# Kernel optimization log

Measured on AMD Instinct MI355X. Metric: run time of the kernel, lower is better.

The kernel has to match this reference:

```python
import numpy as np
import jax
import jax.numpy as jnp
from jax import lax


D_MODEL = 2048
BATCH = 4
SEQ = 2048
DEPTH = 1

GLA_HEADS = 4
GLA_DK = D_MODEL // 2
GLA_DV = D_MODEL
GLA_HK = GLA_DK // GLA_HEADS
GLA_HV = GLA_DV // GLA_HEADS
GLA_GATE_RANK = 16
GLA_TAU = 16.0
GLA_CHUNK = 64

NSA_HEADS = 16
NSA_KV_HEADS = 4
NSA_GROUP = NSA_HEADS // NSA_KV_HEADS
NSA_HD = D_MODEL // NSA_HEADS
CMP_STRIDE = 16
CMP_LEN = 2 * CMP_STRIDE
CMP_HIDDEN = 256
SLC_BLOCK = 64
SLC_TOPN = 16
WINDOW = 512
NSA_Q_BLOCK = 32

D_FF = ((8 * D_MODEL // 3 + 255) // 256) * 256

IN_SPLIT_SIZES = (GLA_DK, GLA_DK, GLA_DV, GLA_DV, GLA_GATE_RANK,
                  NSA_HEADS * NSA_HD, 6 * NSA_KV_HEADS * NSA_HD, 3 * NSA_HEADS,
                  2 * D_MODEL)
IN_WIDTH = sum(IN_SPLIT_SIZES)

NEG_INF = -1e30
RMS_EPS = 1e-6


def rms_norm(x, g):
    xf = x.astype(jnp.float32)
    y = xf * lax.rsqrt(jnp.mean(xf * xf, axis=-1, keepdims=True) + RMS_EPS)
    return (y * g.astype(jnp.float32)).astype(x.dtype)


def masked_softmax(s, valid):
    s = jnp.where(valid, s.astype(jnp.float32), NEG_INF)
    return jnp.where(valid, jax.nn.softmax(s, axis=-1), 0.0)


def gla_mixer(q, k, v, r, gate_lr, w_gate, b_gate, norm_g):
    B, S, _ = q.shape
    C = GLA_CHUNK
    n = S // C
    H = GLA_HEADS
    f32 = jnp.float32
    log_a = jax.nn.log_sigmoid((gate_lr @ w_gate + b_gate).astype(f32)) / GLA_TAU

    def heads(t, d):
        return t.astype(f32).reshape(B, n, C, H, d).transpose(0, 3, 1, 2, 4)

    qh = heads(q, GLA_HK) * (GLA_HK ** -0.5)
    kh = heads(k, GLA_HK)
    vh = heads(v, GLA_HV)
    b = jnp.cumsum(heads(log_a, GLA_HK), axis=3)
    b_last = b[:, :, :, -1:]
    q_dec = qh * jnp.exp(b)
    k_dec = kh * jnp.exp(-b)
    k_end = kh * jnp.exp(b_last - b)
    causal = jnp.tril(jnp.ones((C, C), dtype=bool))
    attn = jnp.where(causal, jnp.einsum('bhncd,bhnsd->bhncs', q_dec, k_dec), 0.0)
    o_intra = jnp.einsum('bhncs,bhnse->bhnce', attn, vh)

    def step(state, inp):
        q_c, k_c, v_c, decay = inp
        o = jnp.einsum('bhcd,bhde->bhce', q_c, state)
        state = decay[..., None] * state + jnp.einsum('bhcd,bhce->bhde', k_c, v_c)
        return state, o

    xs = (jnp.moveaxis(q_dec, 2, 0), jnp.moveaxis(k_end, 2, 0), jnp.moveaxis(vh, 2, 0),
          jnp.moveaxis(jnp.exp(b_last[:, :, :, 0]), 2, 0))
    state0 = jnp.zeros((B, H, GLA_HK, GLA_HV), f32)
    _, o_inter = lax.scan(step, state0, xs)
    o = o_intra + jnp.moveaxis(o_inter, 0, 2)
    o = o.transpose(0, 2, 3, 1, 4).reshape(B, S, H, GLA_HV)
    o = rms_norm(o, norm_g) * jax.nn.silu(r.astype(f32).reshape(B, S, H, GLA_HV))
    return o.reshape(B, S, GLA_DV).astype(q.dtype)


def compress_blocks(t, pe, w1, w2):
    b, hk, s, hd = t.shape
    chunks = t.reshape(b, hk, s // CMP_STRIDE, CMP_STRIDE, hd)
    blocks = jnp.concatenate([chunks[:, :, :-1], chunks[:, :, 1:]], axis=3) + pe
    flat = blocks.reshape(b, hk, blocks.shape[2], CMP_LEN * hd)
    return jax.nn.silu(flat @ w1) @ w2


def cmp_to_slc_weights(n_cmp, n_slc):
    c0 = np.arange(n_cmp)[:, None] * CMP_STRIDE
    s0 = np.arange(n_slc)[None, :] * SLC_BLOCK
    ov = np.clip(np.minimum(c0 + CMP_LEN, s0 + SLC_BLOCK) - np.maximum(c0, s0), 0, None)
    return jnp.asarray(ov / CMP_LEN, dtype=jnp.float32)


def nsa_mixer(q, kv, gate_logits, pe_k, w_ck1, w_ck2, pe_v, w_cv1, w_cv2):
    B, S, _ = q.shape
    Hk, G, hd, Q = NSA_KV_HEADS, NSA_GROUP, NSA_HD, NSA_Q_BLOCK
    qh = q.reshape(B, S, Hk, G, hd).transpose(0, 2, 3, 1, 4) * (hd ** -0.5)
    kvh = kv.reshape(B, S, 6, Hk, hd).transpose(2, 0, 3, 1, 4)
    k_c_raw, v_c_raw, k_s, v_s, k_w, v_w = (kvh[i] for i in range(6))
    k_cmp = compress_blocks(k_c_raw, pe_k, w_ck1, w_ck2)
    v_cmp = compress_blocks(v_c_raw, pe_v, w_cv1, w_cv2)
    n_cmp = k_cmp.shape[2]
    n_slc = S // SLC_BLOCK
    top_n = min(SLC_TOPN, n_slc)
    m_cs = cmp_to_slc_weights(n_cmp, n_slc)
    cmp_end = jnp.arange(n_cmp) * CMP_STRIDE + CMP_LEN - 1
    blk = jnp.arange(n_slc)
    k_sb = k_s.reshape(B, Hk, n_slc, SLC_BLOCK, hd)
    v_sb = v_s.reshape(B, Hk, n_slc, SLC_BLOCK, hd)
    pad = ((0, 0), (0, 0), (WINDOW, 0), (0, 0))
    k_wp = jnp.pad(k_w, pad)
    v_wp = jnp.pad(v_w, pad)
    gates = jax.nn.sigmoid(gate_logits.astype(jnp.float32)).reshape(B, S, 3, Hk, G).transpose(2, 0, 3, 4, 1)
    gather = jax.vmap(jax.vmap(lambda blocks, idx: blocks[idx]))

    def block(i):
        start = i * Q
        t = start + jnp.arange(Q)
        qb = lax.dynamic_slice_in_dim(qh, start, Q, axis=3)
        s_c = jnp.einsum('bhgqd,bhcd->bhgqc', qb, k_cmp)
        p_c = masked_softmax(s_c, cmp_end[None, :] <= t[:, None])
        o_c = jnp.einsum('bhgqc,bhcd->bhgqd', p_c, v_cmp)
        imp = jnp.einsum('bhgqc,cn->bhqn', p_c, m_cs)
        cur = t[:, None] // SLC_BLOCK
        forced = (blk[None, :] == 0) | (blk[None, :] == cur) | (blk[None, :] == cur - 1)
        imp = jnp.where(forced, jnp.inf, imp)
        imp = jnp.where(blk[None, :] * SLC_BLOCK <= t[:, None], imp, -jnp.inf)
        _, idx = lax.top_k(imp, top_n)
        k_sel = gather(k_sb, idx)
        v_sel = gather(v_sb, idx)
        pos = idx[..., None] * SLC_BLOCK + jnp.arange(SLC_BLOCK)
        valid_sel = (pos <= t[:, None, None])[:, :, None].reshape(B, Hk, 1, Q, top_n * SLC_BLOCK)
        s_s = jnp.einsum('bhgqd,bhqnkd->bhgqnk', qb, k_sel).reshape(B, Hk, G, Q, top_n * SLC_BLOCK)
        p_s = masked_softmax(s_s, valid_sel)
        o_s = jnp.einsum('bhgqm,bhqmd->bhgqd', p_s, v_sel.reshape(B, Hk, Q, top_n * SLC_BLOCK, hd))
        k_win = lax.dynamic_slice_in_dim(k_wp, start, Q + WINDOW, axis=2)
        v_win = lax.dynamic_slice_in_dim(v_wp, start, Q + WINDOW, axis=2)
        kpos = start - WINDOW + jnp.arange(Q + WINDOW)
        valid_w = (kpos[None, :] <= t[:, None]) & (kpos[None, :] > t[:, None] - WINDOW) & (kpos[None, :] >= 0)
        s_w = jnp.einsum('bhgqd,bhkd->bhgqk', qb, k_win)
        p_w = masked_softmax(s_w, valid_w)
        o_w = jnp.einsum('bhgqk,bhkd->bhgqd', p_w, v_win)
        gb = lax.dynamic_slice_in_dim(gates, start, Q, axis=4)[..., None]
        return gb[0] * o_c + gb[1] * o_s + gb[2] * o_w

    out = lax.map(block, jnp.arange(S // Q))
    out = out.transpose(1, 0, 4, 2, 3, 5).reshape(B, S, NSA_HEADS * hd)
    return out.astype(q.dtype)


def setup_inputs(seed: int = 0) -> dict:
    key = jax.random.key(seed)
    ks = jax.random.split(key, 24)
    L = DEPTH
    f32 = jnp.float32

    def nrm(k, shape, fan_in):
        return jax.random.normal(k, shape, f32) * (fan_in ** -0.5)

    def gain(k, shape):
        return 1.0 + 0.02 * jax.random.normal(k, shape, f32)

    cin = CMP_LEN * NSA_HD
    return {
        'x': jax.random.normal(ks[0], (BATCH, SEQ, D_MODEL), f32),
        'g_mix': gain(ks[1], (L, D_MODEL)),
        'w_in': nrm(ks[2], (L, D_MODEL, IN_WIDTH), D_MODEL),
        'w_gla_gate': nrm(ks[3], (L, GLA_GATE_RANK, GLA_DK), GLA_GATE_RANK),
        'b_gla_gate': 0.1 * jax.random.normal(ks[4], (L, GLA_DK), f32),
        'g_gla_out': gain(ks[5], (L, GLA_HV)),
        'pe_cmp_k': 0.1 * jax.random.normal(ks[6], (L, CMP_LEN, NSA_HD), f32),
        'w_cmp_k1': nrm(ks[7], (L, cin, CMP_HIDDEN), cin),
        'w_cmp_k2': nrm(ks[8], (L, CMP_HIDDEN, NSA_HD), CMP_HIDDEN),
        'pe_cmp_v': 0.1 * jax.random.normal(ks[9], (L, CMP_LEN, NSA_HD), f32),
        'w_cmp_v1': nrm(ks[10], (L, cin, CMP_HIDDEN), cin),
        'w_cmp_v2': nrm(ks[11], (L, CMP_HIDDEN, NSA_HD), CMP_HIDDEN),
        'w_proj_gla': nrm(ks[12], (L, GLA_DV, D_MODEL), GLA_DV),
        'w_proj_nsa': nrm(ks[13], (L, NSA_HEADS * NSA_HD, D_MODEL), NSA_HEADS * NSA_HD),
        'w_out': nrm(ks[14], (L, D_MODEL, D_MODEL), D_MODEL),
        'g_ffn': gain(ks[15], (L, D_MODEL)),
        'w_ffn_gate': nrm(ks[16], (L, D_MODEL, D_FF), D_MODEL),
        'w_ffn_up': nrm(ks[17], (L, D_MODEL, D_FF), D_MODEL),
        'w_ffn_down': nrm(ks[18], (L, D_FF, D_MODEL), D_FF),
        'g_final': gain(ks[19], (D_MODEL,)),
    }


def reference(x, g_mix, w_in, w_gla_gate, b_gla_gate, g_gla_out, pe_cmp_k, w_cmp_k1, w_cmp_k2,
              pe_cmp_v, w_cmp_v1, w_cmp_v2, w_proj_gla, w_proj_nsa, w_out, g_ffn,
              w_ffn_gate, w_ffn_up, w_ffn_down, g_final):
    split_points = [int(v) for v in np.cumsum(IN_SPLIT_SIZES)[:-1]]
    for l in range(DEPTH):
        h = rms_norm(x, g_mix[l])
        z = h @ w_in[l]
        gq, gk, gv, gr, glr, nq, nkv, ngate, mgate = jnp.split(z, split_points, axis=-1)
        o_gla = gla_mixer(gq, gk, gv, gr, glr, w_gla_gate[l], b_gla_gate[l], g_gla_out[l])
        o_nsa = nsa_mixer(nq, nkv, ngate, pe_cmp_k[l], w_cmp_k1[l], w_cmp_k2[l],
                          pe_cmp_v[l], w_cmp_v1[l], w_cmp_v2[l])
        gate_a, gate_b = jnp.split(jax.nn.sigmoid(mgate), 2, axis=-1)
        merged = gate_a * (o_gla @ w_proj_gla[l]) + gate_b * (o_nsa @ w_proj_nsa[l])
        x = x + merged @ w_out[l]
        h = rms_norm(x, g_ffn[l])
        x = x + (jax.nn.silu(h @ w_ffn_gate[l]) * (h @ w_ffn_up[l])) @ w_ffn_down[l]
    return rms_norm(x, g_final)
```

## Files before the change

### kernel.hip

```cpp
#include <hip/hip_runtime.h>
#include <hip/hip_cooperative_groups.h>
#include <cstdio>
#include <cstdint>
namespace cg = cooperative_groups;
#define MK_N_LAUNCHES 1
#define REPEAT_MASK 0
namespace pg8 {
#define PG8_LAS __attribute__((address_space(3)))
typedef unsigned short bf16_t;
typedef short bf16x8 __attribute__((ext_vector_type(8)));
typedef float f32x4 __attribute__((ext_vector_type(4)));
typedef unsigned u32x4 __attribute__((ext_vector_type(4)));
constexpr int BM = 256, BK = 64, HALF = 128, HTB = HALF * BK * 2  , STAGE_BYTES = 8 * HTB, NXCD = 8, WGM = 8;

__host__ __device__ __forceinline__ int lds_byte(int r, int c) { const int st = (r >> 4) * 2 + (c >> 5), rr = r & 15, cc = c & 31, ob = rr * 64 + cc * 2; return st * 1024 + (ob ^ (((ob >> 9) & 1) << 5)); }
__host__ __device__ __forceinline__ void stage_rc(int b, int& R, int& C) { const int st = b / 1024, sb = b % 1024, swz = sb ^ (((sb >> 9) & 1) << 5); R = (st >> 1) * 16 + swz / 64; C = (st & 1) * 32 + (swz % 64) / 2; }
__host__ __device__ __forceinline__ int perm32(int rho) { const int n = rho >> 4, i = rho & 15; return 8 * (i >> 2) + 4 * n + (i & 3); }

struct Unit { int pm, pn; };
struct Gemm { const bf16_t* A; const bf16_t* Bt; int M, N, K; };

struct StaticOrder {
    int nM, nN, nwg, G, c;
    __host__ __device__ void init(int M, int N, int G_, int c_) { nM = M / BM; nN = N / BM; nwg = nM * nN; G = G_; c = c_; }
// ... 181 lines not shown
                for (int m = 0; m < 4; ++m)
#pragma unroll
                    for (int n = 0; n < 2; ++n) acc[a][b][m][n] = (f32x4){0.f, 0.f, 0.f, 0.f};
        cur = nxt; cA = nA; cB = nB; ++ui;
        if constexpr (ALIGN_EPI) { if (wr == 1) PG8_BAR; }
    }
    PG8_WAIT_V(0);
    if constexpr (!ALIGN_EPI) { if (wr == 0) PG8_BAR; }
    PG8_BAR;
    if constexpr (Epi::AFTER_DRAIN) { E.fused(acc, cur, wr, wc, fr, fq, lds, wid, lane); S.done(cur); }
#undef PG8_SA
#undef PG8_SB
#undef PG8_STAGE
#undef PG8_LDA
#undef PG8_LDB
#undef PG8_MMA
#undef PG8_WAIT_V
#undef PG8_WAIT_L
#undef PG8_BAR
#undef PG8_SCHED
}
}

constexpr int NB = 4, SEQ = 2048, DM = 2048, MTOK = NB * SEQ;
constexpr int INW = 15424, DFF = 5632;
constexpr int ZW = 15616;
constexpr int ZGQ = 0, ZGK = 1024, ZGV = 2048, ZGR = 4096, ZNQ = 6144, ZNKV = 8192, ZMG = 11264, ZGLR = 15360, ZNG = 15376;
constexpr float RMS_EPS = 1e-6f;
constexpr size_t MiB = 1u << 20;
constexpr size_t WS_CTL = 0, CTL_ZERO_BYTES = 1 * MiB;
constexpr size_t WS_BIAS1 = 4096;
constexpr size_t WS_WINT = 1 * MiB, WS_WPG = 62 * MiB, WS_WPN = 70 * MiB, WS_WOUT = 78 * MiB, WS_W1T = 86 * MiB, WS_W2T = 90 * MiB;
constexpr size_t WS_KC = 91 * MiB, WS_VCT = 91 * MiB + 512 * 1024, WS_DECAY = 92 * MiB, WS_VTS = 93 * MiB, WS_VTW = 101 * MiB, WS_ATT = 109 * MiB;
constexpr size_t WS_QD = 113 * MiB, WS_KET = 129 * MiB, WS_ON = 113 * MiB  ;
constexpr size_t WS_BUFA = 145 * MiB  , WS_BUFB = 177 * MiB  , WS_Z = 209 * MiB;
constexpr size_t WS_WGU = 209 * MiB, WS_WD = 253 * MiB, WS_ACT = 275 * MiB  ;
constexpr size_t WS_END = 453 * MiB;
constexpr int LDS_BYTES = 147456;

#define LAS __attribute__((address_space(3)))
#define DI __device__ __forceinline__
typedef unsigned short bf16;
typedef unsigned v4u __attribute__((ext_vector_type(4)));
typedef unsigned v2u __attribute__((ext_vector_type(2)));
typedef float f32x4 __attribute__((ext_vector_type(4)));
typedef float f32x16 __attribute__((ext_vector_type(16)));
typedef short bf16x8 __attribute__((ext_vector_type(8)));
typedef float f32x2_t __attribute__((ext_vector_type(2)));
typedef __bf16 bf16x2_t __attribute__((ext_vector_type(2)));
#define MFMA32(a, b, c) __builtin_amdgcn_mfma_f32_32x32x16_bf16((a), (b), (c), 0, 0, 0)
#define MFMA16(a, b, c) __builtin_amdgcn_mfma_f32_16x16x32_bf16((a), (b), (c), 0, 0, 0)
#define LDS_WAIT() asm volatile("s_waitcnt lgkmcnt(0)" ::: "memory")
#define BAR_LDS() do { asm volatile("s_waitcnt lgkmcnt(0)" ::: "memory"); __builtin_amdgcn_s_barrier(); asm volatile("" ::: "memory"); } while (0)

DI unsigned f2bf(float f) { unsigned u = __builtin_bit_cast(unsigned, f); return (u + 0x7fffu + ((u >> 16) & 1u)) >> 16; }
DI unsigned pk2(float lo, float hi) { f32x2_t v = {lo, hi}; bf16x2_t b = __builtin_convertvector(v, bf16x2_t); return __builtin_bit_cast(unsigned, b); }
DI float bf2f(bf16 b) { return __uint_as_float(((unsigned)b) << 16); }
DI float blo(unsigned w) { return __uint_as_float(w << 16); }
DI float bhi(unsigned w) { return __uint_as_float(w & 0xffff0000u); }
DI float sigm(float x) { return 1.0f / (1.0f + __expf(-x)); }
DI float wave_sum(float v) {
#pragma unroll
    for (int o = 1; o < 64; o <<= 1) v += __shfl_xor(v, o);
    return v;
}
DI bf16x8 pack8(float a0, float a1, float a2, float a3, float a4, float a5, float a6, float a7) {
    v4u p; p.x = pk2(a0, a1); p.y = pk2(a2, a3); p.z = pk2(a4, a5); p.w = pk2(a6, a7); return __builtin_bit_cast(bf16x8, p);
}

struct Args {
    const float* in[20]; float* out; unsigned char* ws; int ph_lo, ph_hi;
};
struct Frame {
    LAS unsigned char* lds; int tid, lane, wave, G, bid;
    const float* x; const float* g_mix; const float* w_in; const float* w_gla_gate; const float* b_gla_gate; const float* g_gla_out;
    const float* pe_k; const float* w_ck1; const float* w_ck2; const float* pe_v; const float* w_cv1; const float* w_cv2;
    const float* w_pg; const float* w_pn; const float* w_out; const float* g_ffn; const float* w_fg; const float* w_fu; const float* w_fd; const float* g_final;
    float* out; unsigned char* ws;
};

struct MapId { DI int operator()(int n) const { return n; } };
struct MapOff { int off; DI int operator()(int n) const { return n + off; } };
struct MapWin { DI int operator()(int n) const {
    if (n < 6144) return n; if (n < 6160) return ZGLR + (n - 6144); if (n < 8208) return ZNQ + (n - 6160);
    if (n < 11280) return ZNKV + (n - 8208); if (n < 11328) return ZNG + (n - 11280); return ZMG + (n - 11328); } };
struct MapGU { int up; DI int operator()(int n) const { return (n >> 7) * 256 + up * 128 + (n & 127); } };

template <class Map>
DI void transpose_item(const float* __restrict__ W, int N, bf16* __restrict__ WT, int Kp, LAS float* scr, int item, int lane, const Map map) {
    const int nblk = N / 32, kb = item / nblk, nb = item - kb * nblk, k0 = 64 * kb, n0 = 32 * nb;
#pragma unroll 8
    for (int i = 0; i < 32; ++i) { const int kk = 2 * i + (lane >> 5); scr[kk * 33 + (lane & 31)] = W[(size_t)(k0 + kk) * N + n0 + (lane & 31)]; }
    LDS_WAIT();
    const int c = lane & 7;
#pragma unroll
    for (int j = 0; j < 4; ++j) { const int n = (lane >> 3) + 8 * j; const LAS float* s = scr + (8 * c) * 33 + n;
        v4u o; o.x = pk2(s[0 * 33], s[1 * 33]); o.y = pk2(s[2 * 33], s[3 * 33]); o.z = pk2(s[4 * 33], s[5 * 33]); o.w = pk2(s[6 * 33], s[7 * 33]);
        *(v4u*)(WT + (size_t)map(n0 + n) * Kp + k0 + 8 * c) = o; }
    LDS_WAIT();
}
template <bool TO_BF16>
DI void rms_row(const float* __restrict__ xrow, const float* __restrict__ g, void* orow, int lane) {
    const f32x4* xr = (const f32x4*)xrow + lane; const f32x4* gr = (const f32x4*)g + lane;
    f32x4 v[8]; float s = 0.f;
#pragma unroll
    for (int j = 0; j < 8; ++j) { v[j] = xr[64 * j]; s += (v[j].x * v[j].x + v[j].y * v[j].y) + (v[j].z * v[j].z + v[j].w * v[j].w); }
    const float rs = rsqrtf(wave_sum(s) * (1.f / DM) + RMS_EPS);
#pragma unroll
    for (int j = 0; j < 8; ++j) { const f32x4 gg = gr[64 * j]; const f32x4 o = v[j] * rs * gg;
        if (TO_BF16) { v2u w; w.x = pk2(o.x, o.y); w.y = pk2(o.z, o.w); ((v2u*)orow)[lane + 64 * j] = w; }
        else ((f32x4*)orow)[lane + 64 * j] = o; }
}

DI void p0_prologue(Frame& F) {
    LAS float* scr = (LAS float*)(F.lds + F.wave * 8448);
    const int gw = F.bid * 8 + F.wave, NGW = F.G * 8;
    bf16* WINT = (bf16*)(F.ws + WS_WINT); bf16* WPG = (bf16*)(F.ws + WS_WPG); bf16* WPN = (bf16*)(F.ws + WS_WPN); bf16* WOUT = (bf16*)(F.ws + WS_WOUT);
    bf16* W1T = (bf16*)(F.ws + WS_W1T); bf16* W2T = (bf16*)(F.ws + WS_W2T);
    constexpr int I_IN = (DM / 64) * (INW / 32), I_P = (DM / 64) * (DM / 32), I_C1 = (4096 / 64) * (256 / 32), I_C2 = (256 / 64) * (128 / 32);
    constexpr int NITEMS = I_IN + 3 * I_P + 2 * I_C1 + 2 * I_C2;
    for (int it = gw; it < NITEMS; it += NGW) {
        int r = it;
        if (r < I_IN) { transpose_item(F.w_in, INW, WINT, DM, scr, r, F.lane, MapWin{}); continue; } r -= I_IN;
        if (r < I_P) { transpose_item(F.w_pg, DM, WPG, DM, scr, r, F.lane, MapId{}); continue; } r -= I_P;
        if (r < I_P) { transpose_item(F.w_pn, DM, WPN, DM, scr, r, F.lane, MapId{}); continue; } r -= I_P;
        if (r < I_P) { transpose_item(F.w_out, DM, WOUT, DM, scr, r, F.lane, MapId{}); continue; } r -= I_P;
        if (r < I_C1) { transpose_item(F.w_ck1, 256, W1T, 4096, scr, r, F.lane, MapId{}); continue; } r -= I_C1;
        if (r < I_C1) { transpose_item(F.w_cv1, 256, W1T, 4096, scr, r, F.lane, MapOff{256}); continue; } r -= I_C1;
        if (r < I_C2) { transpose_item(F.w_ck2, 128, W2T, 256, scr, r, F.lane, MapId{}); continue; } r -= I_C2;
        transpose_item(F.w_cv2, 128, W2T, 256, scr, r, F.lane, MapOff{128});
    }
    bf16* H = (bf16*)(F.ws + WS_BUFA);
    for (int m = gw; m < MTOK; m += NGW) rms_row<true>(F.x + (size_t)m * DM, F.g_mix, H + (size_t)m * DM, F.lane);
    float* bias1 = (float*)(F.ws + WS_BIAS1);
    for (int it = gw; it < 128; it += NGW) {
        const int which = it >> 6, kc = it & 63; const float* pe = which ? F.pe_v : F.pe_k; const float* w1 = which ? F.w_cv1 : F.w_ck1;
        float a[4] = {0.f, 0.f, 0.f, 0.f};
        for (int kk = kc * 64; kk < kc * 64 + 64; ++kk) { const float p = pe[kk];
#pragma unroll
            for (int q = 0; q < 4; ++q) a[q] += p * w1[(size_t)kk * 256 + F.lane + 64 * q]; }
#pragma unroll
        for (int q = 0; q < 4; ++q) atomicAdd(bias1 + which * 256 + F.lane + 64 * q, a[q]);
    }
}
DI void p7_norm_ffnw(Frame& F) {
    LAS float* scr = (LAS float*)(F.lds + F.wave * 8448);
    const int gw = F.bid * 8 + F.wave, NGW = F.G * 8;
    bf16* WGU = (bf16*)(F.ws + WS_WGU); bf16* WD = (bf16*)(F.ws + WS_WD);
    constexpr int I_G = (DM / 64) * (DFF / 32), I_D = (DFF / 64) * (DM / 32);
    for (int it = gw; it < 2 * I_G + I_D; it += NGW) {
        int r = it;
        if (r < I_G) { transpose_item(F.w_fg, DFF, WGU, DM, scr, r, F.lane, MapGU{0}); continue; } r -= I_G;
        if (r < I_G) { transpose_item(F.w_fu, DFF, WGU, DM, scr, r, F.lane, MapGU{1}); continue; } r -= I_G;
        transpose_item(F.w_fd, DM, WD, DFF, scr, r, F.lane, MapId{});
    }
    bf16* H2 = (bf16*)(F.ws + WS_BUFB);
    for (int m = gw; m < MTOK; m += NGW) rms_row<true>(F.out + (size_t)m * DM, F.g_ffn, H2 + (size_t)m * DM, F.lane);
}
DI void p10_final(Frame& F) {
    const int gw = F.bid * 8 + F.wave, NGW = F.G * 8;
    for (int m = gw; m < MTOK; m += NGW) rms_row<false>(F.out + (size_t)m * DM, F.g_final, F.out + (size_t)m * DM, F.lane);
}

DI void g1_item(Frame& F, int item) {
    const bf16* Z = (const bf16*)(F.ws + WS_Z);
    bf16* QD = (bf16*)(F.ws + WS_QD); bf16* KET = (bf16*)(F.ws + WS_KET); bf16* ATT = (bf16*)(F.ws + WS_ATT); float* DECAY = (float*)(F.ws + WS_DECAY);
    const int bh = item >> 5, c = item & 31, b = bh >> 2, h = bh & 3;
    const size_t t0 = (size_t)b * SEQ + c * 64;
// ... 92 lines not shown
        }
    }
    __syncthreads();
}
DI void vt_item(Frame& F, int item) {
    const bf16* Z = (const bf16*)(F.ws + WS_Z);
    const int dhalf = item & 1, tile = (item >> 1) & 31, hk = (item >> 6) & 3, b = (item >> 8) & 3, which = item >> 10;
    bf16* VT = (bf16*)(F.ws + (which ? WS_VTW : WS_VTS));
    LAS bf16* scr = (LAS bf16*)(F.lds + F.wave * 8448);
    const int lane = F.lane;
    const bf16* src = Z + ((size_t)b * SEQ + tile * 64) * ZW + ZNKV + (3 + 2 * which) * 512 + hk * 128 + dhalf * 64;
#pragma unroll
    for (int p = 0; p < 8; ++p) { const int tok = 8 * p + (lane >> 3), d8 = (lane & 7) * 8; const v4u v = *(const v4u*)(src + (size_t)tok * ZW + d8);
        LAS unsigned* dst = (LAS unsigned*)(scr + tok * 66 + d8); dst[0] = v.x; dst[1] = v.y; dst[2] = v.z; dst[3] = v.w; }
    LDS_WAIT();
#pragma unroll
    for (int p = 0; p < 8; ++p) { const int d = 8 * p + (lane >> 3), t8 = (lane & 7) * 8; unsigned short e[8];
#pragma unroll
        for (int q = 0; q < 8; ++q) e[q] = scr[(t8 + q) * 66 + d];
        v4u o; o.x = e[0] | ((unsigned)e[1] << 16); o.y = e[2] | ((unsigned)e[3] << 16); o.z = e[4] | ((unsigned)e[5] << 16); o.w = e[6] | ((unsigned)e[7] << 16);
        *(v4u*)(VT + (((size_t)b * 4 + hk) * 128 + dhalf * 64 + d) * SEQ + tile * 64 + t8) = o; }
    LDS_WAIT();
}
DI void p2_prep(Frame& F) {
    if (F.G == 256) {
        if (F.bid < 128) { n1_item(F, F.bid); g1_item(F, F.bid); }
        else { for (int k = 0; k < 3; ++k) g1_item(F, 128 + (F.bid - 128) * 3 + k); }
    } else { for (int it = F.bid; it < 128 + 512; it += F.G) { if (it < 128) n1_item(F, it); else g1_item(F, it - 128); } }
    __syncthreads();
    const int gw = F.bid * 8 + F.wave, NGW = F.G * 8;
    for (int it = gw; it < 2048; it += NGW) vt_item(F, it);
}

DI void g2_item(Frame& F, int item) {
    const bf16* Z = (const bf16*)(F.ws + WS_Z);
    const bf16* QD = (const bf16*)(F.ws + WS_QD); const bf16* KET = (const bf16*)(F.ws + WS_KET); const bf16* ATT = (const bf16*)(F.ws + WS_ATT); const float* DECAY = (const float*)(F.ws + WS_DECAY);
    float* O = F.out;
    const int bh = item >> 4, js = item & 15, b = bh >> 2, h = bh & 3;
    LAS bf16* ST = (LAS bf16*)(F.lds);
    LAS bf16* VT = (LAS bf16*)(F.lds + 16896);
    const int tid = F.tid, w = F.wave, fr = F.lane & 15, fq = F.lane >> 4, mt = w >> 1, nt = w & 1;
    for (int e = tid; e < 4224; e += 512) ((LAS unsigned*)ST)[e] = 0u;
    f32x4 Sacc[2][2];
#pragma unroll
    for (int a = 0; a < 2; ++a)
#pragma unroll
        for (int c2 = 0; c2 < 2; ++c2) Sacc[a][c2] = (f32x4){0.f, 0.f, 0.f, 0.f};
    const int vtok = tid >> 3, vd4 = (tid & 7) * 4;
    const size_t vcol = ZGV + h * 512 + 32 * js;
    v2u vv_n; bf16x8 aatt_n[2], aqd_n[8], aket_n[2][2]; f32x4 dec_n[2];
#define G2_LOAD(cc) do { const size_t itemc_ = (size_t)bh * 32 + (cc), t0_ = (size_t)b * SEQ + (cc) * 64; \
        vv_n = *(const v2u*)(Z + (t0_ + vtok) * ZW + vcol + vd4); \
        _Pragma("unroll") for (int s = 0; s < 2; ++s) aatt_n[s] = *(const bf16x8*)(ATT + itemc_ * 4096 + (16 * mt + fr) * 64 + 32 * s + 8 * fq); \
        _Pragma("unroll") for (int s = 0; s < 8; ++s) aqd_n[s] = *(const bf16x8*)(QD + (t0_ + 16 * mt + fr) * 1024 + h * 256 + 32 * s + 8 * fq); \
        _Pragma("unroll") for (int mi = 0; mi < 2; ++mi) { \
            _Pragma("unroll") for (int s = 0; s < 2; ++s) aket_n[mi][s] = *(const bf16x8*)(KET + (itemc_ * 256 + 32 * w + 16 * mi + fr) * 64 + 32 * s + 8 * fq); \
            dec_n[mi] = *(const f32x4*)(DECAY + itemc_ * 256 + 32 * w + 16 * mi + 4 * fq); } } while (0)
    G2_LOAD(0);
    for (int c = 0; c < 32; ++c) {
        const size_t t0 = (size_t)b * SEQ + c * 64;
        const v2u vv = vv_n;
        bf16x8 aatt[2], aqd[8], aket[2][2]; f32x4 dec[2];
#pragma unroll
        for (int s = 0; s < 2; ++s) aatt[s] = aatt_n[s];
#pragma unroll
        for (int s = 0; s < 8; ++s) aqd[s] = aqd_n[s];
#pragma unroll
        for (int mi = 0; mi < 2; ++mi) { aket[mi][0] = aket_n[mi][0]; aket[mi][1] = aket_n[mi][1]; dec[mi] = dec_n[mi]; }
        if (c + 1 < 32) G2_LOAD(c + 1);
        VT[(vd4 + 0) * 72 + vtok] = (bf16)(vv.x & 0xffffu); VT[(vd4 + 1) * 72 + vtok] = (bf16)(vv.x >> 16);
        VT[(vd4 + 2) * 72 + vtok] = (bf16)(vv.y & 0xffffu); VT[(vd4 + 3) * 72 + vtok] = (bf16)(vv.y >> 16);
        BAR_LDS();
        f32x4 o = {0.f, 0.f, 0.f, 0.f};
#pragma unroll
        for (int s = 0; s < 2; ++s) { const bf16x8 bb = *(const LAS bf16x8*)(VT + (16 * nt + fr) * 72 + 32 * s + 8 * fq); o = MFMA16(aatt[s], bb, o); }
#pragma unroll
        for (int s = 0; s < 8; ++s) { const bf16x8 bb = *(const LAS bf16x8*)(ST + (16 * nt + fr) * 264 + 32 * s + 8 * fq); o = MFMA16(aqd[s], bb, o); }
#pragma unroll
        for (int jj = 0; jj < 4; ++jj) O[(t0 + 16 * mt + 4 * fq + jj) * 2048 + h * 512 + 32 * js + 16 * nt + fr] = o[jj];
#pragma unroll
        for (int mi = 0; mi < 2; ++mi)
#pragma unroll
            for (int ni = 0; ni < 2; ++ni) { f32x4 a = Sacc[mi][ni] * dec[mi];
#pragma unroll
                for (int s = 0; s < 2; ++s) { const bf16x8 bb = *(const LAS bf16x8*)(VT + (16 * ni + fr) * 72 + 32 * s + 8 * fq); a = MFMA16(aket[mi][s], bb, a); }
                Sacc[mi][ni] = a; }
        BAR_LDS();
#pragma unroll
        for (int mi = 0; mi < 2; ++mi)
#pragma unroll
            for (int ni = 0; ni < 2; ++ni) { v2u wv; wv.x = pk2(Sacc[mi][ni][0], Sacc[mi][ni][1]); wv.y = pk2(Sacc[mi][ni][2], Sacc[mi][ni][3]);
                *(LAS v2u*)(ST + (16 * ni + fr) * 264 + 32 * w + 16 * mi + 4 * fq) = wv; }
    }
    BAR_LDS();
}
#undef G2_LOAD
DI void p3_scan(Frame& F) { for (int it = F.bid; it < 256; it += F.G) g2_item(F, it); }

DI void gla_out_row(Frame& F, int rowh) {
    const bf16* Z = (const bf16*)(F.ws + WS_Z); bf16* OG = (bf16*)(F.ws + WS_BUFB);
    const int t = rowh >> 2, h = rowh & 3, lane = F.lane;
    const f32x4* op = (const f32x4*)(F.out + (size_t)t * 2048 + h * 512) + lane;
    const f32x4 a = op[0], bq = op[64];
    float s = (a.x * a.x + a.y * a.y) + (a.z * a.z + a.w * a.w) + (bq.x * bq.x + bq.y * bq.y) + (bq.z * bq.z + bq.w * bq.w);
    const float rs = rsqrtf(wave_sum(s) * (1.f / 512.f) + RMS_EPS);
#pragma unroll
    for (int q = 0; q < 2; ++q) { const f32x4 v = q ? bq : a; const f32x4 g = ((const f32x4*)F.g_gla_out)[lane + 64 * q];
        const v2u rw = *(const v2u*)(Z + (size_t)t * ZW + ZGR + h * 512 + 4 * lane + 256 * q);
        const float r0 = blo(rw.x), r1 = bhi(rw.x), r2 = blo(rw.y), r3 = bhi(rw.y);
        v2u w; w.x = pk2(v.x * rs * g.x * (r0 * sigm(r0)), v.y * rs * g.y * (r1 * sigm(r1))); w.y = pk2(v.z * rs * g.z * (r2 * sigm(r2)), v.w * rs * g.w * (r3 * sigm(r3)));
        *(v2u*)(OG + (size_t)t * 2048 + h * 512 + 4 * lane + 256 * q) = w; }
}
DI int pi_key(int r) { return (r & ~12) | ((r & 4) << 1) | ((r & 8) >> 1); }

constexpr int KB_PITCH = 272, VB_PITCH = 144, KB_BYTES = 64 * KB_PITCH, KV_BUF = KB_BYTES + 128 * VB_PITCH;
constexpr int NSA_X = 2 * KV_BUF;
constexpr int NSA_IMPR = KV_BUF  , NSA_MSK = NSA_X + 69632, NSA_END = NSA_MSK + 256;
static_assert(NSA_END <= LDS_BYTES, "NSA LDS map");
struct TileRegs { v4u k[2], v[2]; };
DI void tile_gload(TileRegs& R, const bf16* kg, size_t kpitch, const bf16* vg, size_t vpitch, int tid) {
#pragma unroll
    for (int j = 0; j < 2; ++j) { const int c = tid + 512 * j;
        R.k[j] = *(const v4u*)(kg + (size_t)(c >> 4) * kpitch + (c & 15) * 8); R.v[j] = *(const v4u*)(vg + (size_t)(c >> 3) * vpitch + (c & 7) * 8); }
}
DI void tile_sstore(const TileRegs& R, LAS unsigned char* buf, int tid) {
#pragma unroll
    for (int j = 0; j < 2; ++j) { const int c = tid + 512 * j;
        *(LAS v4u*)(buf + (c >> 4) * KB_PITCH + (c & 15) * 16) = R.k[j]; *(LAS v4u*)(buf + KB_BYTES + (c >> 3) * VB_PITCH + (c & 7) * 16) = R.v[j]; }
}
DI void qk_lds(f32x16& x0, f32x16& x1, const LAS unsigned char* kb, const bf16x8 (&qf)[8]) {
// ... 147 lines not shown
#pragma unroll
                for (int i2 = 0; i2 < 16; i2 += 2) { LAS unsigned* ap = oacc_l + (dt * 8 + (i2 >> 1)) * 64; const unsigned pw = *ap;
                    *ap = pk2(blo(pw) + f * o[dt][i2], bhi(pw) + f * o[dt][i2 + 1]); o[dt][i2] = 0.f; o[dt][i2 + 1] = 0.f; }
            m = -1e30f; l = 0.f;
        }
        const bool win = i >= nsel; const int n = win ? wlo + (i - nsel) : i;
        LAS unsigned char* bufc = (i & 1) ? buf1 : buf0;
        f32x16 x0, x1; qk_lds(x0, x1, bufc + kboff, qf);
        const bool rowok = win ? true : (((mymask >> n) & 1u) != 0u);
        if (n == qt || (win && n == qt - 8)) {
            const int lim = t - 64 * n, lo_lim = win ? lim - 512 : -100000;
#pragma unroll
            for (int i2 = 0; i2 < 16; ++i2) { const int kk = 16 * (i2 >> 3) + 8 * hh + (i2 & 7);
                x0[i2] = (kk <= lim && kk > lo_lim) ? x0[i2] : -INFINITY; x1[i2] = (kk + 32 <= lim && kk + 32 > lo_lim) ? x1[i2] : -INFINITY; }
        }
        softmax_step(x0, x1, m, l, o, rowok, CS);
        pv_lds(o, x0, x1, bufc + vboff);
        if (i + 1 < ntile) tile_sstore(R, (i & 1) ? buf0 : buf1, tid);
        BAR_LDS();
    }
    {
        l += __shfl_xor(l, 32);
        const float f = l > 0.f ? gate_w / l : 0.f;
        bf16* op = ON + trow * 2048 + head * 128 + 4 * hh;
#pragma unroll
        for (int dt = 0; dt < 4; ++dt)
#pragma unroll
            for (int a4 = 0; a4 < 4; ++a4) { const unsigned p0 = oacc_l[(dt * 8 + 2 * a4) * 64], p1 = oacc_l[(dt * 8 + 2 * a4 + 1) * 64];
                v2u wv; wv.x = pk2(blo(p0) + f * o[dt][4 * a4], bhi(p0) + f * o[dt][4 * a4 + 1]); wv.y = pk2(blo(p1) + f * o[dt][4 * a4 + 2], bhi(p1) + f * o[dt][4 * a4 + 3]);
                *(v2u*)(op + 32 * dt + 8 * a4) = wv; }
    }
    BAR_LDS();
}
DI void p4_nsa(Frame& F) {
    const int gw = F.bid * 8 + F.wave, NGW = F.G * 8;
    for (int rh = gw; rh < MTOK * 4; rh += NGW) gla_out_row(F, rh);
    __syncthreads();
    for (int it = F.bid; it < 256; it += F.G) {
        const int bhk = it >> 4, q = it & 15;
#pragma unroll 1
        for (int k2 = 0; k2 < 2; ++k2) nsa_item(F, bhk * 32 + (k2 ? q : 31 - q));
    }
}

#define XB_TMO      128
#define XB_XCNT(j)  (256  + 64 * (j))
#define XB_XSUB(j)  (1280 + 64 * (j))
#define XB_XGEN(j)  (2304 + 64 * (j))
#define XB_TOP      3328
#define XB_TOPGEN   3392
#define XCD_BAR_WORDS 3456
#define XB_SPIN_CAP (1u << 18)

__device__ __forceinline__ unsigned xb_ld(unsigned* p)              { return __hip_atomic_load(p, __ATOMIC_RELAXED, __HIP_MEMORY_SCOPE_AGENT); }
__device__ __forceinline__ unsigned xb_add(unsigned* p, unsigned v) { return __hip_atomic_fetch_add(p, v, __ATOMIC_RELAXED, __HIP_MEMORY_SCOPE_AGENT); }
__device__ __forceinline__ unsigned xb_xcc_id() { return (unsigned)__builtin_amdgcn_s_getreg((3 << 11) | 20) & 0xFu; }
#define XB_SPIN(cond, bar) do { unsigned _sp = 0; while (cond) { __builtin_amdgcn_s_sleep(1); \
    if ((++_sp & 255u) == 0u) { if (xb_ld(&(bar)[XB_TMO])) break; if (_sp > XB_SPIN_CAP) { atomicAdd(&(bar)[XB_TMO], 1u); break; } } } } while (0)
struct XcdBarrier {
    unsigned* bar; unsigned x;
    volatile LAS unsigned* st;
};

__device__ __forceinline__ XcdBarrier xcd_barrier_post(unsigned* bar, volatile LAS unsigned* st) {
    XcdBarrier b; b.bar = bar; b.x = xb_xcc_id(); b.st = st;
    if (threadIdx.x == 0) (void)xb_add(&bar[XB_XCNT(b.x)], 1u);
    return b;
}
__device__ __forceinline__ void xcd_barrier_complete(unsigned* bar, unsigned x, unsigned& nloc, unsigned& nx) {
    const unsigned G = gridDim.x * gridDim.y * gridDim.z;
    unsigned sum, cnt, mine, sp = 0u;
    for (;;) {
        sum = 0u; cnt = 0u; mine = 0u;
#pragma unroll
        for (unsigned j = 0; j < 16; ++j) { const unsigned c = xb_ld(&bar[XB_XCNT(j)]); sum += c; cnt += (c > 0u) ? 1u : 0u; mine = (j == x) ? c : mine; }
// ... 27 lines not shown
        } else {
            XB_SPIN(xb_ld(&bar[XB_XGEN(b.x)]) == gen, bar);
            __builtin_amdgcn_fence(__ATOMIC_ACQUIRE, "agent");
            asm volatile("s_waitcnt vmcnt(0)" ::: "memory");
        }
    }
    __syncthreads();
}

#ifndef MK_N_LAUNCHES
#define MK_N_LAUNCHES 1
#endif
constexpr int N_PHASES = 11;
__global__ void __launch_bounds__(512, 2) hybrid_fwd(Args args) {
    extern __shared__ __attribute__((aligned(16))) unsigned char lds_raw[];
    Frame F;
    F.lds = (LAS unsigned char*)lds_raw;
    F.tid = threadIdx.x; F.lane = F.tid & 63; F.wave = __builtin_amdgcn_readfirstlane(F.tid >> 6); F.G = gridDim.x; F.bid = blockIdx.x;
    F.x = args.in[0]; F.g_mix = args.in[1]; F.w_in = args.in[2]; F.w_gla_gate = args.in[3]; F.b_gla_gate = args.in[4]; F.g_gla_out = args.in[5];
    F.pe_k = args.in[6]; F.w_ck1 = args.in[7]; F.w_ck2 = args.in[8]; F.pe_v = args.in[9]; F.w_cv1 = args.in[10]; F.w_cv2 = args.in[11];
    F.w_pg = args.in[12]; F.w_pn = args.in[13]; F.w_out = args.in[14]; F.g_ffn = args.in[15]; F.w_fg = args.in[16]; F.w_fu = args.in[17]; F.w_fd = args.in[18]; F.g_final = args.in[19];
    F.out = args.out; F.ws = args.ws;
    const int lo = args.ph_lo, hi = args.ph_hi;
    volatile LAS unsigned* bst = (volatile LAS unsigned*)(F.lds + LDS_BYTES - 64);
    if (F.tid < 16) bst[F.tid] = 0u;
    __syncthreads();
    XcdBarrier xbar = xcd_barrier_post((unsigned*)(F.ws + WS_CTL + 65536), bst);
    if (lo < 0) cg::this_grid().sync();
    typedef pg8::bf16_t pb;
#ifndef PH_MASK
#define PH_MASK 0x7ff
#endif
#define IN(k) (((PH_MASK >> (k)) & 1) && lo <= (k) && (k) < hi)
#define SEAM(k) do { if (IN(k) && IN((k) + 1)) xcd_barrier(xbar); } while (0)
    if (IN(0)) { p0_prologue(F); } SEAM(0);
    if (IN(1)) {
        pg8::Gemm g{(const pb*)(F.ws + WS_BUFA), (const pb*)(F.ws + WS_WINT), MTOK, ZW, DM}; pg8::StaticOrder S; S.init(MTOK, ZW, F.G, F.bid);
        pg8::EpiBf16Plain E{(pb*)(F.ws + WS_Z), ZW};
        pg8::gemm_phase<pg8::EpiBf16Plain, pg8::StaticOrder, true, true>(F.lds, g, S, E);
    } SEAM(1);
#ifndef REPEAT_MASK
#define REPEAT_MASK 0
#endif
#define NREP(k) (1 + ((REPEAT_MASK >> (k)) & 1))
    if (IN(2)) { for (int rep = 0; rep < NREP(2); ++rep) p2_prep(F); } SEAM(2);
    if (IN(3)) { for (int rep = 0; rep < NREP(3); ++rep) p3_scan(F); } SEAM(3);
    if (IN(4)) { for (int rep = 0; rep < NREP(4); ++rep) p4_nsa(F); } SEAM(4);
    if (IN(5)) {
        { pg8::Gemm g{(const pb*)(F.ws + WS_BUFB), (const pb*)(F.ws + WS_WPG), MTOK, DM, DM}; pg8::StaticOrder S; S.init(MTOK, DM, F.G, F.bid);
          pg8::EpiGate<false> E{(pb*)(F.ws + WS_BUFA), (const pb*)(F.ws + WS_Z) + ZMG, DM, ZW};
          pg8::gemm_phase<pg8::EpiGate<false>, pg8::StaticOrder, true, true>(F.lds, g, S, E); }
        { pg8::Gemm g{(const pb*)(F.ws + WS_ON), (const pb*)(F.ws + WS_WPN), MTOK, DM, DM}; pg8::StaticOrder S; S.init(MTOK, DM, F.G, F.bid);
          pg8::EpiGate<true> E{(pb*)(F.ws + WS_BUFA), (const pb*)(F.ws + WS_Z) + ZMG + 2048, DM, ZW};
          pg8::gemm_phase<pg8::EpiGate<true>, pg8::StaticOrder, true, true>(F.lds, g, S, E); }
    } SEAM(5);
    if (IN(6)) {
        pg8::Gemm g{(const pb*)(F.ws + WS_BUFA), (const pb*)(F.ws + WS_WOUT), MTOK, DM, DM}; pg8::StaticOrder S; S.init(MTOK, DM, F.G, F.bid);
        pg8::EpiResF32 E{F.x, F.out, DM};
        pg8::gemm_phase<pg8::EpiResF32, pg8::StaticOrder, true, true>(F.lds, g, S, E);
    } SEAM(6);
    if (IN(7)) { for (int rep = 0; rep < NREP(7); ++rep) p7_norm_ffnw(F); } SEAM(7);
    if (IN(8)) {
        pg8::Gemm g{(const pb*)(F.ws + WS_BUFB), (const pb*)(F.ws + WS_WGU), MTOK, 2 * DFF, DM}; pg8::StaticOrder S; S.init(MTOK, 2 * DFF, F.G, F.bid);
        pg8::EpiSwiGLU E{(pb*)(F.ws + WS_ACT), DFF};
        pg8::gemm_phase<pg8::EpiSwiGLU, pg8::StaticOrder, true, true>(F.lds, g, S, E);
    } SEAM(8);
    if (IN(9)) {
        pg8::Gemm g{(const pb*)(F.ws + WS_ACT), (const pb*)(F.ws + WS_WD), MTOK, DM, DFF}; pg8::StaticOrder S; S.init(MTOK, DM, F.G, F.bid);
        pg8::EpiResF32 E{F.out, F.out, DM};
        pg8::gemm_phase<pg8::EpiResF32, pg8::StaticOrder, true, true>(F.lds, g, S, E);
    } SEAM(9);
    if (IN(10)) { p10_final(F); }
#undef IN
#undef SEAM
}

extern "C" void kernel_launch(void* const* d_in, const int* in_sizes, int n_in, void* d_out, int out_size, void* d_ws, size_t ws_size, hipStream_t stream) {
    static int grid = 0;
    if (grid == 0) {
        if (n_in != 20 || in_sizes[0] != MTOK * DM || out_size != MTOK * DM || ws_size < WS_END) {
            fprintf(stderr, "kernel_launch: unexpected shapes (n_in %d, in0 %d, out %d, ws %zu < %zu); nothing launched\n", n_in, n_in > 0 ? in_sizes[0] : -1, out_size, ws_size, (size_t)WS_END); grid = -1; return; }
        int dev = 0, cus = 0, per_cu = 0;
        if (hipGetDevice(&dev) != hipSuccess || hipDeviceGetAttribute(&cus, hipDeviceAttributeMultiprocessorCount, dev) != hipSuccess) { grid = -1; return; }
        if (hipFuncSetAttribute((const void*)hybrid_fwd, hipFuncAttributeMaxDynamicSharedMemorySize, LDS_BYTES) != hipSuccess) { fprintf(stderr, "kernel_launch: hipFuncSetAttribute failed\n"); grid = -1; return; }
        if (hipOccupancyMaxActiveBlocksPerMultiprocessor(&per_cu, (const void*)hybrid_fwd, 512, LDS_BYTES) != hipSuccess || per_cu < 1) { fprintf(stderr, "kernel_launch: occupancy query says %d blocks per CU\n", per_cu); per_cu = 1; }
        (void)hipGetLastError();
        grid = cus * (per_cu > 1 ? 1 : per_cu);
    }
    if (grid < 0) return;
    (void)hipMemsetAsync((char*)d_ws + WS_CTL, 0, CTL_ZERO_BYTES, stream);
    Args a{};
    for (int i = 0; i < 20; ++i) a.in[i] = (const float*)d_in[i];
    a.out = (float*)d_out; a.ws = (unsigned char*)d_ws;
#if MK_N_LAUNCHES == 1
    a.ph_lo = 0; a.ph_hi = N_PHASES;
// ... 8 lines not shown
```

Before: 1.755 ms.

## Merge GLA scan with NSA attention phase using dynamic work queue

Fuses the GLA chunk scan and the NSA attention into one phase. The scan now processes 64 value columns per item (128 items), and the remaining blocks pull NSA items from an atomic work queue in reverse order. The GLA output-norm rows move to their own later phase, and workspace buffers are reassigned (NSA output moved to BUFA, the merged buffer moved to the old ON slot) so the two producers can coexist. Also defers the scan's global output stores by one chunk to overlap them with the next loads, and batches weight-transpose loads in registers. This adds atomic queue overhead and higher register pressure in the scan.

```diff
diff --git a/kernel.hip b/kernel.hip
--- a/kernel.hip
+++ b/kernel.hip
@@ -237,8 +237,8 @@
 constexpr size_t WS_BIAS1 = 4096;
 constexpr size_t WS_WINT = 1 * MiB, WS_WPG = 62 * MiB, WS_WPN = 70 * MiB, WS_WOUT = 78 * MiB, WS_W1T = 86 * MiB, WS_W2T = 90 * MiB;
 constexpr size_t WS_KC = 91 * MiB, WS_VCT = 91 * MiB + 512 * 1024, WS_DECAY = 92 * MiB, WS_VTS = 93 * MiB, WS_VTW = 101 * MiB, WS_ATT = 109 * MiB;
-constexpr size_t WS_QD = 113 * MiB, WS_KET = 129 * MiB, WS_ON = 113 * MiB  ;
-constexpr size_t WS_BUFA = 145 * MiB  , WS_BUFB = 177 * MiB  , WS_Z = 209 * MiB;
+constexpr size_t WS_QD = 113 * MiB, WS_KET = 129 * MiB, WS_MERGED = 113 * MiB  ;
+constexpr size_t WS_BUFA = 145 * MiB  , WS_ON = 145 * MiB, WS_BUFB = 177 * MiB  , WS_Z = 209 * MiB;
 constexpr size_t WS_WGU = 209 * MiB, WS_WD = 253 * MiB, WS_ACT = 275 * MiB  ;
 constexpr size_t WS_END = 453 * MiB;
 constexpr int LDS_BYTES = 147456;
@@ -294,8 +294,11 @@
 template <class Map>
 DI void transpose_item(const float* __restrict__ W, int N, bf16* __restrict__ WT, int Kp, LAS float* scr, int item, int lane, const Map map) {
     const int nblk = N / 32, kb = item / nblk, nb = item - kb * nblk, k0 = 64 * kb, n0 = 32 * nb;
-#pragma unroll 8
-    for (int i = 0; i < 32; ++i) { const int kk = 2 * i + (lane >> 5); scr[kk * 33 + (lane & 31)] = W[(size_t)(k0 + kk) * N + n0 + (lane & 31)]; }
+    float tv[32];
+#pragma unroll
+    for (int i = 0; i < 32; ++i) { const int kk = 2 * i + (lane >> 5); tv[i] = W[(size_t)(k0 + kk) * N + n0 + (lane & 31)]; }
+#pragma unroll
+    for (int i = 0; i < 32; ++i) { const int kk = 2 * i + (lane >> 5); scr[kk * 33 + (lane & 31)] = tv[i]; }
     LDS_WAIT();
     const int c = lane & 7;
 #pragma unroll
@@ -317,7 +320,7 @@
         else ((f32x4*)orow)[lane + 64 * j] = o; }
 }
 
-DI void p0_prologue(Frame& F) {
+DI void p0_prologue(Frame& F, bool with_bias) {
     LAS float* scr = (LAS float*)(F.lds + F.wave * 8448);
     const int gw = F.bid * 8 + F.wave, NGW = F.G * 8;
     bf16* WINT = (bf16*)(F.ws + WS_WINT); bf16* WPG = (bf16*)(F.ws + WS_WPG); bf16* WPN = (bf16*)(F.ws + WS_WPN); bf16* WOUT = (bf16*)(F.ws + WS_WOUT);
@@ -338,7 +341,7 @@
     bf16* H = (bf16*)(F.ws + WS_BUFA);
     for (int m = gw; m < MTOK; m += NGW) rms_row<true>(F.x + (size_t)m * DM, F.g_mix, H + (size_t)m * DM, F.lane);
     float* bias1 = (float*)(F.ws + WS_BIAS1);
-    for (int it = gw; it < 128; it += NGW) {
+    if (with_bias) for (int it = gw; it < 128; it += NGW) {
         const int which = it >> 6, kc = it & 63; const float* pe = which ? F.pe_v : F.pe_k; const float* w1 = which ? F.w_cv1 : F.w_ck1;
         float a[4] = {0.f, 0.f, 0.f, 0.f};
         for (int kk = kc * 64; kk < kc * 64 + 64; ++kk) { const float p = pe[kk];
@@ -497,34 +500,41 @@
     for (int it = gw; it < 2048; it += NGW) vt_item(F, it);
 }
 
+template <int NT>
 DI void g2_item(Frame& F, int item) {
+    constexpr int DV = 32 * NT, NJ = 16 / NT, ST_BYTES = DV * 264 * 2;
     const bf16* Z = (const bf16*)(F.ws + WS_Z);
     const bf16* QD = (const bf16*)(F.ws + WS_QD); const bf16* KET = (const bf16*)(F.ws + WS_KET); const bf16* ATT = (const bf16*)(F.ws + WS_ATT); const float* DECAY = (const float*)(F.ws + WS_DECAY);
     float* O = F.out;
-    const int bh = item >> 4, js = item & 15, b = bh >> 2, h = bh & 3;
+    const int bh = item / NJ, js = item % NJ, b = bh >> 2, h = bh & 3;
     LAS bf16* ST = (LAS bf16*)(F.lds);
-    LAS bf16* VT = (LAS bf16*)(F.lds + 16896);
-    const int tid = F.tid, w = F.wave, fr = F.lane & 15, fq = F.lane >> 4, mt = w >> 1, nt = w & 1;
-    for (int e = tid; e < 4224; e += 512) ((LAS unsigned*)ST)[e] = 0u;
-    f32x4 Sacc[2][2];
+    LAS bf16* VT = (LAS bf16*)(F.lds + ST_BYTES);
+    const int tid = F.tid, w = F.wave, fr = F.lane & 15, fq = F.lane >> 4, mt = w >> 1, nt0 = (w & 1) * NT;
+    for (int e = tid; e < ST_BYTES / 4; e += 512) ((LAS unsigned*)ST)[e] = 0u;
+    f32x4 Sacc[2][2 * NT];
 #pragma unroll
     for (int a = 0; a < 2; ++a)
 #pragma unroll
-        for (int c2 = 0; c2 < 2; ++c2) Sacc[a][c2] = (f32x4){0.f, 0.f, 0.f, 0.f};
-    const int vtok = tid >> 3, vd4 = (tid & 7) * 4;
-    const size_t vcol = ZGV + h * 512 + 32 * js;
-    v2u vv_n; bf16x8 aatt_n[2], aqd_n[8], aket_n[2][2]; f32x4 dec_n[2];
+        for (int c2 = 0; c2 < 2 * NT; ++c2) Sacc[a][c2] = (f32x4){0.f, 0.f, 0.f, 0.f};
+    const int vtok = tid >> 3, vd4 = (tid & 7) * 4 * NT;
+    const size_t vcol = ZGV + h * 512 + DV * js;
+    v2u vv_n[NT]; bf16x8 aatt_n[2], aqd_n[8], aket_n[2][2]; f32x4 dec_n[2];
 #define G2_LOAD(cc) do { const size_t itemc_ = (size_t)bh * 32 + (cc), t0_ = (size_t)b * SEQ + (cc) * 64; \
-        vv_n = *(const v2u*)(Z + (t0_ + vtok) * ZW + vcol + vd4); \
+        _Pragma("unroll") for (int q = 0; q < NT; ++q) vv_n[q] = *(const v2u*)(Z + (t0_ + vtok) * ZW + vcol + vd4 + 4 * q); \
         _Pragma("unroll") for (int s = 0; s < 2; ++s) aatt_n[s] = *(const bf16x8*)(ATT + itemc_ * 4096 + (16 * mt + fr) * 64 + 32 * s + 8 * fq); \
         _Pragma("unroll") for (int s = 0; s < 8; ++s) aqd_n[s] = *(const bf16x8*)(QD + (t0_ + 16 * mt + fr) * 1024 + h * 256 + 32 * s + 8 * fq); \
         _Pragma("unroll") for (int mi = 0; mi < 2; ++mi) { \
             _Pragma("unroll") for (int s = 0; s < 2; ++s) aket_n[mi][s] = *(const bf16x8*)(KET + (itemc_ * 256 + 32 * w + 16 * mi + fr) * 64 + 32 * s + 8 * fq); \
             dec_n[mi] = *(const f32x4*)(DECAY + itemc_ * 256 + 32 * w + 16 * mi + 4 * fq); } } while (0)
     G2_LOAD(0);
+    f32x4 o_prev[NT];
+#pragma unroll
+    for (int q = 0; q < NT; ++q) o_prev[q] = (f32x4){0.f, 0.f, 0.f, 0.f};
     for (int c = 0; c < 32; ++c) {
         const size_t t0 = (size_t)b * SEQ + c * 64;
-        const v2u vv = vv_n;
+        v2u vv[NT];
+#pragma unroll
+        for (int q = 0; q < NT; ++q) vv[q] = vv_n[q];
         bf16x8 aatt[2], aqd[8], aket[2][2]; f32x4 dec[2];
 #pragma unroll
         for (int s = 0; s < 2; ++s) aatt[s] = aatt_n[s];
@@ -532,21 +542,28 @@
         for (int s = 0; s < 8; ++s) aqd[s] = aqd_n[s];
 #pragma unroll
         for (int mi = 0; mi < 2; ++mi) { aket[mi][0] = aket_n[mi][0]; aket[mi][1] = aket_n[mi][1]; dec[mi] = dec_n[mi]; }
+        if (c > 0) {
+#pragma unroll
+            for (int q = 0; q < NT; ++q)
+#pragma unroll
+                for (int jj = 0; jj < 4; ++jj) O[(t0 - 64 + 16 * mt + 4 * fq + jj) * 2048 + h * 512 + DV * js + 16 * (nt0 + q) + fr] = o_prev[q][jj]; }
         if (c + 1 < 32) G2_LOAD(c + 1);
-        VT[(vd4 + 0) * 72 + vtok] = (bf16)(vv.x & 0xffffu); VT[(vd4 + 1) * 72 + vtok] = (bf16)(vv.x >> 16);
-        VT[(vd4 + 2) * 72 + vtok] = (bf16)(vv.y & 0xffffu); VT[(vd4 + 3) * 72 + vtok] = (bf16)(vv.y >> 16);
+#pragma unroll
+        for (int q = 0; q < NT; ++q) {
+            VT[(vd4 + 4 * q + 0) * 72 + vtok] = (bf16)(vv[q].x & 0xffffu); VT[(vd4 + 4 * q + 1) * 72 + vtok] = (bf16)(vv[q].x >> 16);
+            VT[(vd4 + 4 * q + 2) * 72 + vtok] = (bf16)(vv[q].y & 0xffffu); VT[(vd4 + 4 * q + 3) * 72 + vtok] = (bf16)(vv[q].y >> 16); }
         BAR_LDS();
-        f32x4 o = {0.f, 0.f, 0.f, 0.f};
-#pragma unroll
-        for (int s = 0; s < 2; ++s) { const bf16x8 bb = *(const LAS bf16x8*)(VT + (16 * nt + fr) * 72 + 32 * s + 8 * fq); o = MFMA16(aatt[s], bb, o); }
-#pragma unroll
-        for (int s = 0; s < 8; ++s) { const bf16x8 bb = *(const LAS bf16x8*)(ST + (16 * nt + fr) * 264 + 32 * s + 8 * fq); o = MFMA16(aqd[s], bb, o); }
-#pragma unroll
-        for (int jj = 0; jj < 4; ++jj) O[(t0 + 16 * mt + 4 * fq + jj) * 2048 + h * 512 + 32 * js + 16 * nt + fr] = o[jj];
+#pragma unroll
+        for (int q = 0; q < NT; ++q) { const int nt = nt0 + q; f32x4 o = {0.f, 0.f, 0.f, 0.f};
+#pragma unroll
+            for (int s = 0; s < 2; ++s) { const bf16x8 bb = *(const LAS bf16x8*)(VT + (16 * nt + fr) * 72 + 32 * s + 8 * fq); o = MFMA16(aatt[s], bb, o); }
+#pragma unroll
+            for (int s = 0; s < 8; ++s) { const bf16x8 bb = *(const LAS bf16x8*)(ST + (16 * nt + fr) * 264 + 32 * s + 8 * fq); o = MFMA16(aqd[s], bb, o); }
+            o_prev[q] = o; }
 #pragma unroll
         for (int mi = 0; mi < 2; ++mi)
 #pragma unroll
-            for (int ni = 0; ni < 2; ++ni) { f32x4 a = Sacc[mi][ni] * dec[mi];
+            for (int ni = 0; ni < 2 * NT; ++ni) { f32x4 a = Sacc[mi][ni] * dec[mi];
 #pragma unroll
                 for (int s = 0; s < 2; ++s) { const bf16x8 bb = *(const LAS bf16x8*)(VT + (16 * ni + fr) * 72 + 32 * s + 8 * fq); a = MFMA16(aket[mi][s], bb, a); }
                 Sacc[mi][ni] = a; }
@@ -554,13 +571,17 @@
 #pragma unroll
         for (int mi = 0; mi < 2; ++mi)
 #pragma unroll
-            for (int ni = 0; ni < 2; ++ni) { v2u wv; wv.x = pk2(Sacc[mi][ni][0], Sacc[mi][ni][1]); wv.y = pk2(Sacc[mi][ni][2], Sacc[mi][ni][3]);
+            for (int ni = 0; ni < 2 * NT; ++ni) { v2u wv; wv.x = pk2(Sacc[mi][ni][0], Sacc[mi][ni][1]); wv.y = pk2(Sacc[mi][ni][2], Sacc[mi][ni][3]);
                 *(LAS v2u*)(ST + (16 * ni + fr) * 264 + 32 * w + 16 * mi + 4 * fq) = wv; }
     }
+    { const size_t t0 = (size_t)b * SEQ + 31 * 64;
+#pragma unroll
+      for (int q = 0; q < NT; ++q)
+#pragma unroll
+          for (int jj = 0; jj < 4; ++jj) O[(t0 + 16 * mt + 4 * fq + jj) * 2048 + h * 512 + DV * js + 16 * (nt0 + q) + fr] = o_prev[q][jj]; }
     BAR_LDS();
 }
 #undef G2_LOAD
-DI void p3_scan(Frame& F) { for (int it = F.bid; it < 256; it += F.G) g2_item(F, it); }
 
 DI void gla_out_row(Frame& F, int rowh) {
     const bf16* Z = (const bf16*)(F.ws + WS_Z); bf16* OG = (bf16*)(F.ws + WS_BUFB);
@@ -774,15 +795,21 @@
     }
     BAR_LDS();
 }
-DI void p4_nsa(Frame& F) {
+DI int queue_next(Frame& F, unsigned* ctr) {
+    LAS int* slot = (LAS int*)(F.lds + LDS_BYTES - 128);
+    if (F.tid == 0) *slot = (int)atomicAdd(ctr, 1u);
+    BAR_LDS(); const int v = *slot; BAR_LDS();
+    return v;
+}
+DI void p3_scan_nsa(Frame& F) {
+    for (int it = F.bid; it < 128; it += F.G) g2_item<2>(F, it);
+    unsigned* ctr = (unsigned*)(F.ws + WS_CTL + 8192);
+#pragma unroll 1
+    for (;;) { const int it = queue_next(F, ctr); if (it >= 512) break; nsa_item(F, (it & 15) * 32 + (31 - (it >> 4))); }
+}
+DI void p4_gla_out(Frame& F) {
     const int gw = F.bid * 8 + F.wave, NGW = F.G * 8;
     for (int rh = gw; rh < MTOK * 4; rh += NGW) gla_out_row(F, rh);
-    __syncthreads();
-    for (int it = F.bid; it < 256; it += F.G) {
-        const int bhk = it >> 4, q = it & 15;
-#pragma unroll 1
-        for (int k2 = 0; k2 < 2; ++k2) nsa_item(F, bhk * 32 + (k2 ? q : 31 - q));
-    }
 }
 
 #define XB_TMO      128
@@ -876,35 +903,35 @@
 #define PH_MASK 0x7ff
 #endif
 #define IN(k) (((PH_MASK >> (k)) & 1) && lo <= (k) && (k) < hi)
+#ifndef REPEAT_MASK
+#define REPEAT_MASK 0
+#endif
+#define NREP(k) (1 + ((REPEAT_MASK >> (k)) & 1))
 #define SEAM(k) do { if (IN(k) && IN((k) + 1)) xcd_barrier(xbar); } while (0)
-    if (IN(0)) { p0_prologue(F); } SEAM(0);
-    if (IN(1)) {
+    if (IN(0)) { for (int rep = 0; rep < NREP(0); ++rep) p0_prologue(F, rep == 0); } SEAM(0);
+    if (IN(1)) for (int rep = 0; rep < NREP(1); ++rep) {
         pg8::Gemm g{(const pb*)(F.ws + WS_BUFA), (const pb*)(F.ws + WS_WINT), MTOK, ZW, DM}; pg8::StaticOrder S; S.init(MTOK, ZW, F.G, F.bid);
         pg8::EpiBf16Plain E{(pb*)(F.ws + WS_Z), ZW};
         pg8::gemm_phase<pg8::EpiBf16Plain, pg8::StaticOrder, true, true>(F.lds, g, S, E);
     } SEAM(1);
-#ifndef REPEAT_MASK
-#define REPEAT_MASK 0
-#endif
-#define NREP(k) (1 + ((REPEAT_MASK >> (k)) & 1))
     if (IN(2)) { for (int rep = 0; rep < NREP(2); ++rep) p2_prep(F); } SEAM(2);
-    if (IN(3)) { for (int rep = 0; rep < NREP(3); ++rep) p3_scan(F); } SEAM(3);
-    if (IN(4)) { for (int rep = 0; rep < NREP(4); ++rep) p4_nsa(F); } SEAM(4);
+    if (IN(3)) { p3_scan_nsa(F); } SEAM(3);
+    if (IN(4)) { p4_gla_out(F); } SEAM(4);
     if (IN(5)) {
         { pg8::Gemm g{(const pb*)(F.ws + WS_BUFB), (const pb*)(F.ws + WS_WPG), MTOK, DM, DM}; pg8::StaticOrder S; S.init(MTOK, DM, F.G, F.bid);
-          pg8::EpiGate<false> E{(pb*)(F.ws + WS_BUFA), (const pb*)(F.ws + WS_Z) + ZMG, DM, ZW};
+          pg8::EpiGate<false> E{(pb*)(F.ws + WS_MERGED), (const pb*)(F.ws + WS_Z) + ZMG, DM, ZW};
           pg8::gemm_phase<pg8::EpiGate<false>, pg8::StaticOrder, true, true>(F.lds, g, S, E); }
         { pg8::Gemm g{(const pb*)(F.ws + WS_ON), (const pb*)(F.ws + WS_WPN), MTOK, DM, DM}; pg8::StaticOrder S; S.init(MTOK, DM, F.G, F.bid);
-          pg8::EpiGate<true> E{(pb*)(F.ws + WS_BUFA), (const pb*)(F.ws + WS_Z) + ZMG + 2048, DM, ZW};
+          pg8::EpiGate<true> E{(pb*)(F.ws + WS_MERGED), (const pb*)(F.ws + WS_Z) + ZMG + 2048, DM, ZW};
           pg8::gemm_phase<pg8::EpiGate<true>, pg8::StaticOrder, true, true>(F.lds, g, S, E); }
     } SEAM(5);
     if (IN(6)) {
-        pg8::Gemm g{(const pb*)(F.ws + WS_BUFA), (const pb*)(F.ws + WS_WOUT), MTOK, DM, DM}; pg8::StaticOrder S; S.init(MTOK, DM, F.G, F.bid);
+        pg8::Gemm g{(const pb*)(F.ws + WS_MERGED), (const pb*)(F.ws + WS_WOUT), MTOK, DM, DM}; pg8::StaticOrder S; S.init(MTOK, DM, F.G, F.bid);
         pg8::EpiResF32 E{F.x, F.out, DM};
         pg8::gemm_phase<pg8::EpiResF32, pg8::StaticOrder, true, true>(F.lds, g, S, E);
     } SEAM(6);
     if (IN(7)) { for (int rep = 0; rep < NREP(7); ++rep) p7_norm_ffnw(F); } SEAM(7);
-    if (IN(8)) {
+    if (IN(8)) for (int rep = 0; rep < NREP(8); ++rep) {
         pg8::Gemm g{(const pb*)(F.ws + WS_BUFB), (const pb*)(F.ws + WS_WGU), MTOK, 2 * DFF, DM}; pg8::StaticOrder S; S.init(MTOK, 2 * DFF, F.G, F.bid);
         pg8::EpiSwiGLU E{(pb*)(F.ws + WS_ACT), DFF};
         pg8::gemm_phase<pg8::EpiSwiGLU, pg8::StaticOrder, true, true>(F.lds, g, S, E);
```

Result: faster. 1.711 ms (-2.5%).
